# Optimization experiments

Measured on AMD Instinct MI355X. Metric: run time of the kernel, lower is better.

Reference implementation:

```python
import jax, jax.numpy as jnp
from jax import lax
import numpy as np

D_MODEL = 1024
BATCH = 16
SEQ = 2048
DEPTH = 2
DEC_BATCH = 8
DEC_SEQ = 8192

HEAD_DIM = 64
DIL_GROUPS = ((128, 1), (512, 4), (2048, 16))
HEADS_PER_GROUP = 4
N_HEADS_A = HEADS_PER_GROUP * len(DIL_GROUPS)
N_HEADS_B = 8
N_HEADS = N_HEADS_A + N_HEADS_B
WIDTH_A = HEADS_PER_GROUP * HEAD_DIM
WIDTH_B = N_HEADS_B * HEAD_DIM
QKV_WIDTH = 3 * N_HEADS * HEAD_DIM
BLK_A = 64
N_BUCKETS = 32
MAX_DISTANCE = 1024
GRID_W = 64
KH_MAX = 8
KW = 16
QRB = 2
QCB = 16
KCB = 32
D_FF = 4 * D_MODEL
N_MOD = 6
EPS = 1e-6
NEG = -1e30


def rms_norm(x, g):
    xf = x.astype(jnp.float32)
    y = xf * lax.rsqrt(jnp.mean(xf * xf, axis=-1, keepdims=True) + EPS)
    return (y * g.astype(jnp.float32)).astype(x.dtype)


def t5_bucket(rel):
    nb = N_BUCKETS // 2
    max_exact = nb // 2
    ret = (rel > 0).astype(np.int32) * nb
    n = np.abs(rel)
    large = max_exact + (np.log(np.maximum(n, 1) / max_exact) / np.log(MAX_DISTANCE / max_exact) * (nb - max_exact)).astype(np.int32)
    large = np.minimum(large, nb - 1)
    return (ret + np.where(n < max_exact, n, large)).astype(np.int32)


def dilated_group(q, k, v, table, d, half):
    B_, L, H, E = q.shape
    n = L // d
    nb = -(-n // BLK_A)
    n_pad = nb * BLK_A

    def sub(t):
        return t.reshape(B_, n, d, H, E).transpose(0, 2, 1, 3, 4)

    qs = jnp.pad(sub(q), ((0, 0), (0, 0), (0, n_pad - n), (0, 0), (0, 0))).reshape(B_, d, nb, BLK_A, H, E)

    def windows(t):
        tp = jnp.pad(sub(t), ((0, 0), (0, 0), (BLK_A, n_pad - n + BLK_A), (0, 0), (0, 0)))
        tp = tp.reshape(B_, d, nb + 2, BLK_A, H, E)
        return jnp.concatenate([tp[:, :, :-2], tp[:, :, 1:-1], tp[:, :, 2:]], axis=3)

    kw, vw = windows(k), windows(v)
    j = np.arange(3 * BLK_A)[None, :] - BLK_A - np.arange(BLK_A)[:, None]
    bias = jnp.transpose(table[t5_bucket(d * j)], (2, 0, 1)).astype(jnp.float32)
    key_idx = np.arange(nb)[:, None] * BLK_A + np.arange(3 * BLK_A)[None, :] - BLK_A
    mask = (np.abs(j) <= half)[None] & ((key_idx >= 0) & (key_idx < n))[:, None, :]
    s = jnp.einsum('bdiqhe,bdikhe->bdihqk', qs, kw, preferred_element_type=jnp.float32) * (HEAD_DIM ** -0.5) + bias
    s = jnp.where(mask[:, None], s, NEG)
    lse = jax.nn.logsumexp(s, axis=-1)
    p = jnp.exp(s - lse[..., None]).astype(v.dtype)
    o = jnp.einsum('bdihqk,bdikhe->bdiqhe', p, vw).reshape(B_, d, n_pad, H, E)[:, :, :n]
    o = o.transpose(0, 2, 1, 3, 4).reshape(B_, L, H, E)
    lse = lse.transpose(0, 1, 2, 4, 3).reshape(B_, d, n_pad, H)[:, :, :n]
    lse = lse.transpose(0, 2, 1, 3).reshape(B_, L, H)
    return o, lse


def dilated_mixer(q, k, v, table):
    B_, L, _, E = q.shape
    outs, lses = [], []
    for g, (w, d) in enumerate(DIL_GROUPS):
        sl = slice(g * HEADS_PER_GROUP, (g + 1) * HEADS_PER_GROUP)
        o, l = dilated_group(q[:, :, sl], k[:, :, sl], v[:, :, sl], table[:, sl], d, w // (2 * d))
        outs.append(o)
        lses.append(l)
    wts = jax.nn.softmax(jnp.stack(lses, axis=0), axis=0)
    o = jnp.sum(wts[..., None].astype(q.dtype) * jnp.stack(outs, axis=0), axis=0)
    return o.reshape(B_, L, WIDTH_A)


def neighborhood_mixer(q, k, v, rpb):
    B_, L, H, E = q.shape
    rows = L // GRID_W
    kh = min(KH_MAX, rows)
    krb = min(kh + 2, rows)
    n_rb = rows // QRB
    n_cb = GRID_W // QCB
    q_rows = np.arange(n_rb)[:, None] * QRB + np.arange(QRB)[None, :]
    r_start = np.clip(q_rows - kh // 2, 0, rows - kh)
    band = np.clip(np.arange(n_rb) * QRB - kh // 2, 0, rows - krb)
    k_rows = band[:, None] + np.arange(krb)[None, :]
    row_ok = (k_rows[:, None, :] >= r_start[:, :, None]) & (k_rows[:, None, :] < r_start[:, :, None] + kh)
    dr = np.clip(k_rows[:, None, :] - q_rows[:, :, None], 1 - KH_MAX, KH_MAX - 1) + KH_MAX - 1
    q_cols = np.arange(n_cb)[:, None] * QCB + np.arange(QCB)[None, :]
    c_start = np.clip(q_cols - KW // 2, 0, GRID_W - KW)
    k_cols = np.clip(np.arange(n_cb) * QCB - KW // 2, 0, GRID_W - KCB)[:, None] + np.arange(KCB)[None, :]
    col_ok = (k_cols[:, None, :] >= c_start[:, :, None]) & (k_cols[:, None, :] < c_start[:, :, None] + KW)
    dc = np.clip(k_cols[:, None, :] - q_cols[:, :, None], 1 - KW, KW - 1) + KW - 1
    qg = q.reshape(B_, rows, GRID_W, H, E)
    kg = k.reshape(B_, rows, GRID_W, H, E)
    vg = v.reshape(B_, rows, GRID_W, H, E)
    scale = HEAD_DIM ** -0.5

    def block(args):
        a, b0, rok, dri = args
        qb = lax.dynamic_slice_in_dim(qg, a * QRB, QRB, axis=1).reshape(B_, QRB, n_cb, QCB, H, E)
        kb = lax.dynamic_slice_in_dim(kg, b0, krb, axis=1)[:, :, k_cols]
        vb = lax.dynamic_slice_in_dim(vg, b0, krb, axis=1)[:, :, k_cols]
        s = jnp.einsum('bqnchd,bknjhd->bnhqckj', qb, kb, preferred_element_type=jnp.float32) * scale
        bias = rpb[:, dri[None, :, None, :, None], dc[:, None, :, None, :]]
        ok = rok[None, :, None, :, None] & col_ok[:, None, :, None, :]
        s = jnp.where(ok[:, None], s + jnp.moveaxis(bias, 0, 1).astype(jnp.float32), NEG)
        p = jax.nn.softmax(s.reshape(s.shape[:-2] + (krb * KCB,)), axis=-1).reshape(s.shape).astype(v.dtype)
        o = jnp.einsum('bnhqckj,bknjhd->bqnchd', p, vb)
        return o.reshape(B_, QRB, GRID_W, H, E)

    xs = (jnp.arange(n_rb, dtype=jnp.int32), jnp.asarray(band, dtype=jnp.int32), jnp.asarray(row_ok), jnp.asarray(dr, dtype=jnp.int32))
    out = lax.map(block, xs)
    return out.transpose(1, 0, 2, 3, 4, 5).reshape(B_, L, H * E)


def layer(x, c, norm1_g, norm2_g, w_mod, b_mod, w_in, q_norm_g, k_norm_g, rel_bias, rpb, w_gate, b_gate, w_up_a, w_up_b, w_o, w_ff1, w_ff2):
    B_, L, _ = x.shape
    mod = (jax.nn.silu(c) @ w_mod + b_mod)[:, None, :]
    sh1, sc1, g1, sh2, sc2, g2 = jnp.split(mod, N_MOD, axis=-1)
    h = rms_norm(x, norm1_g) * (1 + sc1) + sh1
    qkv = (h @ w_in).reshape(B_, L, 3, N_HEADS, HEAD_DIM)
    q = rms_norm(qkv[:, :, 0], q_norm_g)
    k = rms_norm(qkv[:, :, 1], k_norm_g)
    v = qkv[:, :, 2]
    o_a = dilated_mixer(q[:, :, :N_HEADS_A], k[:, :, :N_HEADS_A], v[:, :, :N_HEADS_A], rel_bias)
    o_b = neighborhood_mixer(q[:, :, N_HEADS_A:], k[:, :, N_HEADS_A:], v[:, :, N_HEADS_A:], rpb)
    gate_a, gate_b = jnp.split(jax.nn.sigmoid(h @ w_gate + b_gate), 2, axis=-1)
    mixed = gate_a * (o_a @ w_up_a) + gate_b * (o_b @ w_up_b)
    x = x + g1 * (mixed @ w_o)
    h2 = rms_norm(x, norm2_g) * (1 + sc2) + sh2
    f = jnp.square(jax.nn.relu(h2 @ w_ff1)) @ w_ff2
    return x + g2 * f


def setup_inputs(seed: int = 0) -> dict:
    key = jax.random.key(seed)
    ks = jax.random.split(key, 20)

    def nrm(k, shape, s):
        return jax.random.normal(k, shape, jnp.float32) * s

    return {
        'x_prompt': nrm(ks[0], (BATCH, SEQ, D_MODEL), 1.0),
        'x_sample': nrm(ks[1], (DEC_BATCH, DEC_SEQ, D_MODEL), 1.0),
        'c_prompt': nrm(ks[2], (BATCH, D_MODEL), 1.0),
        'c_sample': nrm(ks[3], (DEC_BATCH, D_MODEL), 1.0),
        'norm1_g': 1.0 + nrm(ks[4], (DEPTH, D_MODEL), 0.05),
        'norm2_g': 1.0 + nrm(ks[5], (DEPTH, D_MODEL), 0.05),
        'w_mod': nrm(ks[6], (DEPTH, D_MODEL, N_MOD * D_MODEL), 0.5 * D_MODEL ** -0.5),
        'b_mod': nrm(ks[7], (DEPTH, N_MOD * D_MODEL), 0.02),
        'w_in': nrm(ks[8], (DEPTH, D_MODEL, QKV_WIDTH), D_MODEL ** -0.5),
        'q_norm_g': 1.0 + nrm(ks[9], (DEPTH, N_HEADS, HEAD_DIM), 0.05),
        'k_norm_g': 1.0 + nrm(ks[10], (DEPTH, N_HEADS, HEAD_DIM), 0.05),
        'rel_bias': nrm(ks[11], (N_BUCKETS, N_HEADS_A), 0.5),
        'rpb': nrm(ks[12], (DEPTH, N_HEADS_B, 2 * KH_MAX - 1, 2 * KW - 1), 0.5),
        'w_gate': nrm(ks[13], (DEPTH, D_MODEL, 2 * D_MODEL), D_MODEL ** -0.5),
        'b_gate': nrm(ks[14], (DEPTH, 2 * D_MODEL), 0.02),
        'w_up_a': nrm(ks[15], (DEPTH, WIDTH_A, D_MODEL), WIDTH_A ** -0.5),
        'w_up_b': nrm(ks[16], (DEPTH, WIDTH_B, D_MODEL), WIDTH_B ** -0.5),
        'w_o': nrm(ks[17], (DEPTH, D_MODEL, D_MODEL), D_MODEL ** -0.5),
        'w_ff1': nrm(ks[18], (DEPTH, D_MODEL, D_FF), D_MODEL ** -0.5),
        'w_ff2': nrm(ks[19], (DEPTH, D_FF, D_MODEL), D_FF ** -0.5),
    }


def reference(x_prompt, x_sample, c_prompt, c_sample, norm1_g, norm2_g, w_mod, b_mod, w_in, q_norm_g, k_norm_g, rel_bias, rpb, w_gate, b_gate, w_up_a, w_up_b, w_o, w_ff1, w_ff2):
    y_prompt = x_prompt
    y_sample = x_sample
    for l in range(DEPTH):
        y_prompt = layer(y_prompt, c_prompt, norm1_g[l], norm2_g[l], w_mod[l], b_mod[l], w_in[l], q_norm_g[l], k_norm_g[l], rel_bias, rpb[l], w_gate[l], b_gate[l], w_up_a[l], w_up_b[l], w_o[l], w_ff1[l], w_ff2[l])
        y_sample = layer(y_sample, c_sample, norm1_g[l], norm2_g[l], w_mod[l], b_mod[l], w_in[l], q_norm_g[l], k_norm_g[l], rel_bias, rpb[l], w_gate[l], b_gate[l], w_up_a[l], w_up_b[l], w_o[l], w_ff1[l], w_ff2[l])
    return (y_prompt, y_sample)
```

## Files before the change

kernel.hip:

```cpp
#include <hip/hip_runtime.h>
#include <hip/hip_cooperative_groups.h>
#include <cstdio>
#include <cstdint>
namespace cg = cooperative_groups;
namespace pg8 {
#define PG8_LAS __attribute__((address_space(3)))
typedef unsigned short bf16_t;
typedef short bf16x8 __attribute__((ext_vector_type(8)));
typedef float f32x4 __attribute__((ext_vector_type(4)));
typedef unsigned u32x4 __attribute__((ext_vector_type(4)));
constexpr int BM = 256, BK = 64, HALF = 128, HTB = HALF * BK * 2  , STAGE_BYTES = 8 * HTB, NXCD = 8, WGM = 8;

__host__ __device__ __forceinline__ int lds_byte(int r, int c) { const int st = (r >> 4) * 2 + (c >> 5), rr = r & 15, cc = c & 31, ob = rr * 64 + cc * 2; return st * 1024 + (ob ^ (((ob >> 9) & 1) << 5)); }
__host__ __device__ __forceinline__ void stage_rc(int b, int& R, int& C) { const int st = b / 1024, sb = b % 1024, swz = sb ^ (((sb >> 9) & 1) << 5); R = (st >> 1) * 16 + swz / 64; C = (st & 1) * 32 + (swz % 64) / 2; }
__host__ __device__ __forceinline__ int perm32(int rho) { const int n = rho >> 4, i = rho & 15; return 8 * (i >> 2) + 4 * n + (i & 3); }

struct Unit { int pm, pn; };
struct Gemm { const bf16_t* A; const bf16_t* Bt; int M, N, K; };

struct StaticOrder {
    int nM, nN, nwg, G, c;
    __host__ __device__ void init(int M, int N, int G_, int c_) { nM = M / BM; nN = N / BM; nwg = nM * nN; G = G_; c = c_; }
    __host__ __device__ bool next(int i, Unit& u) const {
        const long L = (long)i * G + c; if (L >= nwg) return false;
// ... 391 lines not shown
        const int row0 = u.pm * 256 + wr * 64 + fr, col0 = u.pn * 256 + wc * 32 + 4 * fq;
        const int b = batch_of(m0 + u.pm * 256);
        const float* gp = gmod + (size_t)b * NMOD + col0; const float* scp = scm + (size_t)b * NMOD + col0; const float* ngp = ng + col0;
        f32x4 gv[2][2];
#pragma unroll
        for (int bj = 0; bj < 2; ++bj)
#pragma unroll
            for (int n = 0; n < 2; ++n) gv[bj][n] = *(const f32x4*)(gp + bj * 128 + n * 16);
#pragma unroll
        for (int ai = 0; ai < 2; ++ai)
#pragma unroll
            for (int m = 0; m < 4; ++m) {
                const int row = row0 + ai * 128 + m * 16;
                const size_t off = (size_t)row * DM + col0;
                float ss = 0.f;
#pragma unroll
                for (int bj = 0; bj < 2; ++bj)
#pragma unroll
                    for (int n = 0; n < 2; ++n) {
                        const f32x4 xv = *(const f32x4*)(xin + off + bj * 128 + n * 16);
                        const f32x4 o = xv + gv[bj][n] * acc[ai][bj][m][n];
                        *(f32x4*)(out + off + bj * 128 + n * 16) = o;
                        ss += (o[0] * o[0] + o[1] * o[1]) + (o[2] * o[2] + o[3] * o[3]);
                        const f32x4 cs = *(const f32x4*)(ngp + bj * 128 + n * 16) * (1.0f + *(const f32x4*)(scp + bj * 128 + n * 16));
                        const f32x4 y = o * cs;
                        u32x2 w; w.x = cvtpk(y[0], y[1]); w.y = cvtpk(y[2], y[3]);
                        *(u32x2*)(XS + off + bj * 128 + n * 16) = w;
                    }
                ss += __shfl_xor(ss, 16); ss += __shfl_xor(ss, 32);
                if (fq == 0) ssqp[(size_t)row * 16 + u.pn * 4 + wc] = ss;
                asm volatile("" ::: "memory");
            }
    }
};
struct EpiF1N {
    static constexpr bool PERM = true, AFTER_DRAIN = false; static constexpr int MIDK = 0;
    bf16_t* U; const float* ssqp; const float* bias; int m0;
    __device__ __forceinline__ void operator()(const pg8::f32x4 (&acc)[2][2][4][2], const pg8::Unit& u, int wr, int wc, int fr, int fq) const {
        const int row0 = u.pm * 256 + wr * 64 + fr, col0 = u.pn * 256 + wc * 32 + 8 * fq;
        const float* bp = bias + (size_t)batch_of(m0 + u.pm * 256) * DFF + col0;
        f32x4 bv[2][2];
#pragma unroll
        for (int bj = 0; bj < 2; ++bj)
#pragma unroll
            for (int n = 0; n < 2; ++n) bv[bj][n] = *(const f32x4*)(bp + bj * 128 + n * 4);
#pragma unroll
        for (int ai = 0; ai < 2; ++ai)
#pragma unroll
            for (int m = 0; m < 4; ++m) {
                const int row = row0 + ai * 128 + m * 16;
                const f32x4* sp = (const f32x4*)(ssqp + (size_t)row * 16);
                const f32x4 s4 = (sp[0] + sp[1]) + (sp[2] + sp[3]);
                const float rs = __builtin_amdgcn_rsqf(((s4[0] + s4[1]) + (s4[2] + s4[3])) * (1.0f / DM) + EPS);
                bf16_t* rowp = U + (size_t)row * DFF + col0;
#pragma unroll
                for (int bj = 0; bj < 2; ++bj) {
                    f32x4 v0 = acc[ai][bj][m][0] * rs + bv[bj][0], v1 = acc[ai][bj][m][1] * rs + bv[bj][1];
#pragma unroll
                    for (int e = 0; e < 4; ++e) { const float a = fmaxf(v0[e], 0.f), b = fmaxf(v1[e], 0.f); v0[e] = a * a; v1[e] = b * b; }
                    u32x4 w; w.x = cvtpk(v0[0], v0[1]); w.y = cvtpk(v0[2], v0[3]); w.z = cvtpk(v1[0], v1[1]); w.w = cvtpk(v1[2], v1[3]);
                    *(u32x4*)(rowp + bj * 128) = w;
                }
                asm volatile("" ::: "memory");
            }
    }
};
struct EpiF1 {
    static constexpr bool PERM = true, AFTER_DRAIN = false; static constexpr int MIDK = 0;
    bf16_t* U; int ldc;
    __device__ __forceinline__ void operator()(const pg8::f32x4 (&acc)[2][2][4][2], const pg8::Unit& u, int wr, int wc, int fr, int fq) const {
        const int row0 = u.pm * 256 + wr * 64 + fr, col0 = u.pn * 256 + wc * 32 + 8 * fq;
        const __amdgpu_buffer_rsrc_t rs = __builtin_amdgcn_make_buffer_rsrc((void*)U, (short)0, (int)0x10000000, 0x00020000);
#pragma unroll
        for (int ai = 0; ai < 2; ++ai)
#pragma unroll
            for (int m = 0; m < 4; ++m) {
                const unsigned roff = (unsigned)(((row0 + ai * 128 + m * 16) * ldc + col0) * 2);
#pragma unroll
                for (int bj = 0; bj < 2; ++bj) {
                    f32x4 v0 = acc[ai][bj][m][0], v1 = acc[ai][bj][m][1];
#pragma unroll
                    for (int e = 0; e < 4; ++e) { const float a = fmaxf(v0[e], 0.f), b = fmaxf(v1[e], 0.f); v0[e] = a * a; v1[e] = b * b; }
                    u32x4 w; w.x = cvtpk(v0[0], v0[1]); w.y = cvtpk(v0[2], v0[3]); w.z = cvtpk(v1[0], v1[1]); w.w = cvtpk(v1[2], v1[3]);
                    __builtin_amdgcn_raw_buffer_store_b128(w, rs, roff + bj * 256, 0,   16);
                }
            }
    }
};

struct Args {
    const float *x_prompt, *x_sample, *c_prompt, *c_sample, *norm1_g, *norm2_g, *w_mod, *b_mod, *w_in, *q_norm_g, *k_norm_g, *rel_bias, *rpb, *w_gate, *b_gate,
        *w_up_a, *w_up_b, *w_o, *w_ff1, *w_ff2;
    float* out; unsigned char* ws;
};

__device__ __forceinline__ float wave_sum(float v) {
#pragma unroll
    for (int o = 1; o < 64; o <<= 1) v += __shfl_xor(v, o);
    return v;
}
__device__ __forceinline__ unsigned f2bf(float f) { unsigned u = __builtin_bit_cast(unsigned, f); return (u + 0x7fffu + ((u >> 16) & 1u)) >> 16; }
__device__ __forceinline__ unsigned pk2(float lo, float hi) { return f2bf(lo) | (f2bf(hi) << 16); }

__device__ __forceinline__ void transpose_item(const float* src, int ldn, bf16_t* dst, int K, LAS float* scr, int lane) {
#pragma unroll 8
    for (int i = 0; i < 32; ++i) { const int kk = 2 * i + (lane >> 5); scr[kk * 33 + (lane & 31)] = src[(size_t)kk * ldn + (lane & 31)]; }
    asm volatile("s_waitcnt lgkmcnt(0)" ::: "memory");
    const int c = lane & 7;
#pragma unroll
    for (int j = 0; j < 4; ++j) { const int n = (lane >> 3) + 8 * j; const LAS float* s = scr + (8 * c) * 33 + n;
        u32x4 o; o.x = pk2(s[0 * 33], s[1 * 33]); o.y = pk2(s[2 * 33], s[3 * 33]); o.z = pk2(s[4 * 33], s[5 * 33]); o.w = pk2(s[6 * 33], s[7 * 33]);
        *(u32x4*)(dst + (size_t)n * K + 8 * c) = o; }
    asm volatile("s_waitcnt lgkmcnt(0)" ::: "memory");
}

__device__ __forceinline__ void gemv24_task(const LAS float* cs, const float* wp  , size_t ldw, float* outp  , size_t ldo, const float* badd, int lane) {
    const int ks = lane >> 4;
    float acc[24];
#pragma unroll
    for (int b = 0; b < 24; ++b) acc[b] = 0.f;
#pragma unroll 1
    for (int i0 = 0; i0 < 256; i0 += 16) {
        float wv[16];
#pragma unroll
        for (int ii = 0; ii < 16; ++ii) wv[ii] = wp[(size_t)(4 * (i0 + ii) + ks) * ldw];
#pragma unroll
        for (int ii = 0; ii < 16; ++ii) {
            const int k = 4 * (i0 + ii) + ks; const float w = wv[ii];
            const LAS f32x4* c4 = (const LAS f32x4*)(cs + k * 24);
#pragma unroll
            for (int j = 0; j < 6; ++j) { const f32x4 v = c4[j]; acc[4 * j + 0] += w * v[0]; acc[4 * j + 1] += w * v[1]; acc[4 * j + 2] += w * v[2]; acc[4 * j + 3] += w * v[3]; }
        }
    }
#pragma unroll
    for (int b = 0; b < 24; ++b) { acc[b] += __shfl_xor(acc[b], 16); acc[b] += __shfl_xor(acc[b], 32); }
    if (ks == 0) {
        const float bm = badd ? *badd : 0.f;
#pragma unroll
        for (int b = 0; b < 24; ++b) outp[(size_t)b * ldo] = acc[b] + bm;
    }
}
__device__ __forceinline__ void phase0(const Args& a, LAS unsigned char* lds, int tid, int lane, int wave, int gw, int NGW, int part) {
    float* mod = (float*)(a.ws + WS_MOD);
    bf16_t* W = (bf16_t*)(a.ws + WS_W);
    if (part == 0 || part == 2) {
    LAS float* cs = (LAS float*)lds;
    for (int idx = tid; idx < 24 * 1024; idx += NTHREADS) {
        const int b = idx >> 10, k = idx & 1023;
        const float c = b < 16 ? a.c_prompt[b * 1024 + k] : a.c_sample[(b - 16) * 1024 + k];
        cs[k * 24 + b] = c / (1.0f + __expf(-c));
    }
    __syncthreads();
    for (int t = blockIdx.x + gridDim.x * wave; t < 768; t += NGW) {
        const int l = t / 384, cb = t % 384, col = cb * 16 + (lane & 15);
        gemv24_task(cs, a.w_mod + (size_t)l * 1024 * NMOD + col, NMOD, mod + (size_t)l * 24 * NMOD + col, NMOD, a.b_mod + l * NMOD + col, lane);
    }
    if (part == 0) return;
    __syncthreads();
    }
    if (part == 1) {
    {
        LAS float* cs = (LAS float*)lds;
        const int kind = blockIdx.x % 3, bi = blockIdx.x / 3, nb3 = (gridDim.x - kind + 2) / 3;
        const float* vsrc = (kind < 2) ? mod + (size_t)(kind * 24) * NMOD + 3072 : mod + (size_t)24 * NMOD;
        for (int idx = tid; idx < 24 * 1024; idx += NTHREADS) { const int b = idx >> 10, k = idx & 1023; cs[k * 24 + b] = vsrc[(size_t)b * NMOD + k]; }
        __syncthreads();
        if (kind < 2) {
// ... 130 lines not shown
        }
}

__device__ __forceinline__ int t5_bucket(int rel) {
    const int n = rel < 0 ? -rel : rel;
    int v = n;
    if (n >= 8) v = 8 + (n >= 15) + (n >= 27) + (n >= 50) + (n >= 91) + (n >= 166) + (n >= 305) + (n >= 559);
    return (rel > 0 ? 16 : 0) + v;
}

__device__ __forceinline__ void dilated_item(const bf16_t* qkv, bf16_t* OA, float* Oacc, float* Lacc, const float* rel_bias, int s0, int L, int t0, int hh,
                                             LAS unsigned char* wlds, int wave, int lane) {
    LAS float* tbl = (LAS float*)(wlds + WL_TBL);
    const int r32 = lane & 31, hi = lane >> 5;
#pragma unroll 1
    for (int g = 2; g >= 0; --g) {
        const int d = 1 << (2 * g), head = 4 * g + hh, n = L / d;
#pragma unroll
        for (int i = 0; i < 3; ++i) { const int idx = lane + 64 * i, j = idx - 96; const bool ok = (j >= -64) && (j <= 64);
            tbl[idx] = ok ? rel_bias[t5_bucket(d * j) * 12 + head] * LOG2E : NEGB; }
#pragma unroll 1
        for (int tt = 0; tt < 2; ++tt) {
            const int ti = 2 * wave + tt;
            int r, jb;
            if (g == 2) { r = ti; jb = 0; } else if (g == 1) { r = ti & 3; jb = ti >> 2; } else { r = 0; jb = ti; }
            const int p0 = t0 / d + 32 * jb;
            const int qrow = s0 + (p0 + r32) * d + r;
            bf16x8 qf[4]; q_load(qf, qkv, qrow, head, lane);
            f32x16 o[2];
#pragma unroll
            for (int rr = 0; rr < 16; ++rr) { o[0][rr] = 0.f; o[1][rr] = 0.f; }
            float lsum = 0.f;
            int kt_lo = -2, kt_hi = 2;
            if (p0 + 32 * kt_lo < 0) kt_lo = -(p0 / 32);
            if (p0 + 32 * kt_hi >= n) kt_hi = (n - p0) / 32 - 1;
            const int ntile = kt_hi - kt_lo + 1;
            KV2 nx;
            pair_load(nx, qkv, s0 + r * n + p0 + 32 * kt_lo, 32, 1, head, ntile < 2 ? ntile : 2, lane);
            pair_stage(nx, wlds, ntile < 2 ? ntile : 2, lane);
    __builtin_amdgcn_s_waitcnt(0);
            __builtin_amdgcn_s_waitcnt(0);
#pragma unroll 1
            for (int tb = 0; tb < ntile; tb += 2) {
                const int nsub = (ntile - tb) < 2 ? (ntile - tb) : 2, nnext = (ntile - tb - 2) < 2 ? (ntile - tb - 2) : 2;
                if (nnext > 0) pair_load(nx, qkv, s0 + r * n + p0 + 32 * (kt_lo + tb + 2), 32, 1, head, nnext, lane);
#pragma unroll
                for (int sub = 0; sub < 2; ++sub) if (sub < nsub) {
                    const int bbase = 32 * (kt_lo + tb + sub) - r32 + 96 + 4 * hi;
                    sub_compute(o, lsum, qf, wlds, sub, lane, [&](int rr) { return tbl[bbase + crow(rr)]; });
                }
                if (nnext > 0) pair_stage(nx, wlds, nnext, lane);
            }
            float lt = lsum + __shfl_xor(lsum, 32);
            float* oa = Oacc + (size_t)qrow * 256 + hh * 64 + 4 * hi;
            if (g != 2) {
#pragma unroll
                for (int dt = 0; dt < 2; ++dt)
#pragma unroll
                    for (int q4 = 0; q4 < 4; ++q4) { const f32x4 pv = *(const f32x4*)(oa + 32 * dt + 8 * q4);
                        o[dt][4 * q4 + 0] += pv[0]; o[dt][4 * q4 + 1] += pv[1]; o[dt][4 * q4 + 2] += pv[2]; o[dt][4 * q4 + 3] += pv[3]; }
                lt += Lacc[(size_t)qrow * 4 + hh];
            }
            if (g != 0) {
#pragma unroll
                for (int dt = 0; dt < 2; ++dt)
#pragma unroll
                    for (int q4 = 0; q4 < 4; ++q4) *(f32x4*)(oa + 32 * dt + 8 * q4) = (f32x4){o[dt][4 * q4 + 0], o[dt][4 * q4 + 1], o[dt][4 * q4 + 2], o[dt][4 * q4 + 3]};
                if (hi == 0) Lacc[(size_t)qrow * 4 + hh] = lt;
            } else {
                const float inv = 1.0f / lt;
                bf16_t* op = OA + (size_t)qrow * 768 + 512 + hh * 64 + 4 * hi;
#pragma unroll
                for (int dt = 0; dt < 2; ++dt)
#pragma unroll
                    for (int q4 = 0; q4 < 4; ++q4) { u32x2 w; w.x = cvtpk(o[dt][4 * q4 + 0] * inv, o[dt][4 * q4 + 1] * inv); w.y = cvtpk(o[dt][4 * q4 + 2] * inv, o[dt][4 * q4 + 3] * inv);
                        *(u32x2*)(op + 32 * dt + 8 * q4) = w; }
            }
        }
        asm volatile("s_waitcnt vmcnt(0) lgkmcnt(0)" ::: "memory");
        __syncthreads();
    }
}

template <class BiasF>
__device__ __forceinline__ void row_compute(f32x16 (&o)[2], float& lsum, const bf16x8 (&qf)[4], const LAS unsigned char* kb, const LAS unsigned char* vb, const BiasF& bias) {
    bf16x8 kf[4];
#pragma unroll
    for (int d0 = 0; d0 < 4; ++d0) kf[d0] = *(const LAS bf16x8*)(kb + d0 * 32);
    f32x16 s;
#pragma unroll
    for (int r = 0; r < 16; ++r) s[r] = 0.f;
#pragma unroll
    for (int d0 = 0; d0 < 4; ++d0) s = __builtin_amdgcn_mfma_f32_32x32x16_bf16(kf[d0], qf[d0], s, 0, 0, 0);
    float ps = 0.f;
#pragma unroll
    for (int r = 0; r < 16; ++r) { const float e = __builtin_amdgcn_exp2f(s[r] + bias(r)); s[r] = e; ps += e; }
    lsum += ps;
    bf16x8 pf[2];
#pragma unroll
    for (int si = 0; si < 2; ++si) { u32x4 w; w.x = cvtpk(s[8 * si + 0], s[8 * si + 1]); w.y = cvtpk(s[8 * si + 2], s[8 * si + 3]); w.z = cvtpk(s[8 * si + 4], s[8 * si + 5]); w.w = cvtpk(s[8 * si + 6], s[8 * si + 7]);
        pf[si] = __builtin_bit_cast(bf16x8, w); }
#pragma unroll
    for (int dt = 0; dt < 2; ++dt)
#pragma unroll
        for (int si = 0; si < 2; ++si) {
            const s16x4 lo = vtr(vb + dt * 4096 + si * 1024), hi4 = vtr(vb + dt * 4096 + si * 1024 + 512);
            const bf16x8 vf = {lo[0], lo[1], lo[2], lo[3], hi4[0], hi4[1], hi4[2], hi4[3]};
            o[dt] = __builtin_amdgcn_mfma_f32_32x32x16_bf16(vf, pf[si], o[dt], 0, 0, 0);
        }
}

__device__ __forceinline__ void nb_item(const bf16_t* qkv, bf16_t* OB, const float* rpb_lh  , int s0, int L, int tq0, int hb,
                                        LAS unsigned char* lds, int wave, int lane) {
    LAS float* tbl = (LAS float*)(lds + wave * WL_BYTES + WL_TBL);
    const int r32 = lane & 31, hi = lane >> 5, head = 12 + hb, tid = wave * 64 + lane;
#pragma unroll
    for (int i = 0; i < 8; ++i) { const int e = lane + 64 * i, dr = e >> 5, dc = e & 31; tbl[e] = (dr < 15 && dc < 31) ? rpb_lh[dr * 31 + dc] * LOG2E : NEGB; }
    const int rows = L >> 6, rmax = rows - 8;
    const int a0 = tq0 >> 7, a = a0 + (wave >> 2), nblk = wave & 3;
    int kc0 = 16 * nblk - 8; kc0 = kc0 < 0 ? 0 : (kc0 > 32 ? 32 : kc0);
    const int qrowg = 2 * a + (r32 >> 4), qcol = 16 * nblk + (r32 & 15);
    int r_start = qrowg - 4; r_start = r_start < 0 ? 0 : (r_start > rmax ? rmax : r_start);
    int c_start = qcol - 8; c_start = c_start < 0 ? 0 : (c_start > 48 ? 48 : c_start);
    int wlo = 2 * a - 4; wlo = wlo < 0 ? 0 : (wlo > rmax ? rmax : wlo);
    int whi = 2 * a - 3; whi = (whi < 0 ? 0 : (whi > rmax ? rmax : whi)) + 7;
    int blo = 2 * a0 - 4; blo = blo < 0 ? 0 : (blo > rmax ? rmax : blo);
    int bhi = 2 * a0 - 1; bhi = (bhi < 0 ? 0 : (bhi > rmax ? rmax : bhi)) + 7;
    const int nrow = bhi - blo + 1;
    const int qrow = s0 + qrowg * 64 + qcol;
    int coff[16];
#pragma unroll
    for (int rr = 0; rr < 16; ++rr) { const int kcol = kc0 + crow(rr) + 4 * hi; coff[rr] = ((unsigned)(kcol - c_start) < 16u) ? (kcol - qcol + 15) : 31; }
    bf16x8 qf[4]; q_load(qf, qkv, qrow, head, lane);
    f32x16 o[2];
#pragma unroll
    for (int rr = 0; rr < 16; ++rr) { o[0][rr] = 0.f; o[1][rr] = 0.f; }
    float lsum = 0.f;
    const bf16_t* gsrc = qkv + (size_t)MC * NQ + ((size_t)head * MC + s0 + (tid >> 3)) * KVROW + (tid & 7) * 8;
    const int kdst = WL_K + (tid >> 3) * KSTR + (tid & 7) * 16, vdst = ((tid & 7) >> 2) * 4096 + (tid >> 3) * 64 + (tid & 3) * 16;
    const int kfo = WL_K + (kc0 + r32) * KSTR + hi * 16;
    const int vro = (kc0 + 4 * hi + ((lane & 15) >> 2)) * 64 + ((lane >> 4) & 1) * 32 + (lane & 3) * 8;
    bf16x8 pk; u32x4 pv;
    { const bf16_t* g = gsrc + (size_t)blo * 64 * KVROW; pk = *(const bf16x8*)g; pv = *(const u32x4*)(g + 64); }
    *(LAS bf16x8*)(lds + kdst) = pk; *(LAS u32x4*)(lds + vdst) = pv;
    if (nrow > 1) { const bf16_t* g = gsrc + (size_t)(blo + 1) * 64 * KVROW; pk = *(const bf16x8*)g; pv = *(const u32x4*)(g + 64); }
#pragma unroll 1
    for (int t = 0; t < nrow; ++t) {
        const int sl = t % 3, sn = (t + 1) % 3;
        if (t + 1 < nrow) { *(LAS bf16x8*)(lds + sn * WL_BYTES + kdst) = pk; *(LAS u32x4*)(lds + sn * WL_BYTES + vdst) = pv; }
        __syncthreads();
        if (t + 2 < nrow) { const bf16_t* g = gsrc + (size_t)(blo + t + 2) * 64 * KVROW; pk = *(const bf16x8*)g; pv = *(const u32x4*)(g + 64); }
        const int krow = blo + t;
        if (krow >= wlo && krow <= whi) {
            const bool row_ok = (krow >= r_start) && (krow < r_start + 8);
            const LAS float* trow = tbl + (row_ok ? (krow - qrowg + 7) : 15) * 32;
            row_compute(o, lsum, qf, lds + sl * WL_BYTES + kfo, lds + sl * WL_BYTES + vro, [&](int rr) { return trow[coff[rr]]; });
        }
    }
    const float lt = lsum + __shfl_xor(lsum, 32);
    const float inv = 1.0f / lt;
    bf16_t* op = OB + (size_t)qrow * 768 + hb * 64 + 4 * hi;
#pragma unroll
    for (int dt = 0; dt < 2; ++dt)
#pragma unroll
        for (int q4 = 0; q4 < 4; ++q4) { u32x2 w; w.x = cvtpk(o[dt][4 * q4 + 0] * inv, o[dt][4 * q4 + 1] * inv); w.y = cvtpk(o[dt][4 * q4 + 2] * inv, o[dt][4 * q4 + 3] * inv);
            *(u32x2*)(op + 32 * dt + 8 * q4) = w; }
    __syncthreads();
}

__device__ __forceinline__ void attn_phase(const Args& a, int l, int m0, LAS unsigned char* lds, int wave, int lane) {
    asm volatile("" : "+v"(lane));
    const bf16_t* qkv = (const bf16_t*)(a.ws + WS_QKV);
    bf16_t* OA = (bf16_t*)(a.ws + WS_OA); bf16_t* OB = OA;
    float* Oacc = (float*)(a.ws + WS_OACC); float* Lacc = (float*)(a.ws + WS_LACC);
    LAS unsigned char* wlds = lds + wave * WL_BYTES;
    constexpr int NHEAVY = (MC / 512) * 4, NLIGHT = (MC / 256) * 8;
#pragma unroll 1
    for (int it = blockIdx.x; it < NHEAVY + NLIGHT; it += gridDim.x) {
        if (it < NHEAVY) {
            const int hh = it & 3, span = it >> 2, grow = m0 + span * 512;
            int sstart, L;
            if (grow < MP) { sstart = grow & ~2047; L = 2048; } else { sstart = MP + ((grow - MP) & ~8191); L = 8192; }
#ifndef SKIP_HEAVY
            dilated_item(qkv, OA, Oacc, Lacc, a.rel_bias, sstart - m0, L, grow - sstart, hh, wlds, wave, lane);
#endif
        } else {
            const int j = it - NHEAVY, hb = j & 7, grow = m0 + (j >> 3) * 256;
            int sstart, L;
            if (grow < MP) { sstart = grow & ~2047; L = 2048; } else { sstart = MP + ((grow - MP) & ~8191); L = 8192; }
#ifndef SKIP_LIGHT
            nb_item(qkv, OB, a.rpb + (size_t)(l * 8 + hb) * (15 * 31), sstart - m0, L, grow - sstart, hb, lds, wave, lane);
#endif
        }
    }
}

#define RLX_AGENT __ATOMIC_RELAXED, __HIP_MEMORY_SCOPE_AGENT
#define XB_TMO      128
#define XB_XCNT(j)  (256  + 64 * (j))
#define XB_XSUB(j)  (1280 + 64 * (j))
#define XB_XGEN(j)  (2304 + 64 * (j))
#define XB_TOP      3328
#define XB_TOPGEN   3392
#define XCD_BAR_WORDS 3456
#define XB_SPIN_CAP (1u << 18)

__device__ __forceinline__ unsigned xb_ld(unsigned* p)              { return __hip_atomic_load(p, __ATOMIC_RELAXED, __HIP_MEMORY_SCOPE_AGENT); }
__device__ __forceinline__ unsigned xb_add(unsigned* p, unsigned v) { return __hip_atomic_fetch_add(p, v, __ATOMIC_RELAXED, __HIP_MEMORY_SCOPE_AGENT); }
__device__ __forceinline__ unsigned xb_xcc_id() { return (unsigned)__builtin_amdgcn_s_getreg((3 << 11) | 20) & 0xFu; }
#define XB_SPIN(cond, bar) do { unsigned _sp = 0; while (cond) { __builtin_amdgcn_s_sleep(1); \
    if ((++_sp & 255u) == 0u) { if (xb_ld(&(bar)[XB_TMO])) break; if (_sp > XB_SPIN_CAP) { atomicAdd(&(bar)[XB_TMO], 1u); break; } } } } while (0)

struct XcdBarrier {
    unsigned* bar; unsigned x;
    volatile LAS unsigned* st;
};

__device__ __forceinline__ XcdBarrier xcd_barrier_post(unsigned* bar, volatile LAS unsigned* st) {
    XcdBarrier b; b.bar = bar; b.x = xb_xcc_id(); b.st = st;
    if (threadIdx.x == 0) (void)xb_add(&bar[XB_XCNT(b.x)], 1u);
    return b;
}
__device__ __forceinline__ void xcd_barrier_complete(unsigned* bar, unsigned x, unsigned& nloc, unsigned& nx) {
    const unsigned G = gridDim.x * gridDim.y * gridDim.z;
    unsigned sum, cnt, mine, sp = 0u;
    for (;;) {
        sum = 0u; cnt = 0u; mine = 0u;
#pragma unroll
        for (unsigned j = 0; j < 16; ++j) { const unsigned c = xb_ld(&bar[XB_XCNT(j)]); sum += c; cnt += (c > 0u) ? 1u : 0u; mine = (j == x) ? c : mine; }
        if (sum == G) break;
        __builtin_amdgcn_s_sleep(1);
        if ((++sp & 255u) == 0u) { if (xb_ld(&bar[XB_TMO])) break; if (sp > XB_SPIN_CAP) { atomicAdd(&bar[XB_TMO], 1u); break; } }
    }
    nloc = mine > 0u ? mine : 1u; nx = cnt > 0u ? cnt : 1u;
}

__device__ __forceinline__ void xcd_barrier(const XcdBarrier& b) {
    asm volatile("s_waitcnt vmcnt(0)" ::: "memory");
    __syncthreads();
    if (threadIdx.x == 0) {
        unsigned* bar = b.bar;
        __builtin_amdgcn_s_waitcnt(0);
        unsigned nloc = b.st[0], nx = b.st[1];
        if (nloc == 0u) { xcd_barrier_complete(bar, b.x, nloc, nx); b.st[0] = nloc; b.st[1] = nx; }
        const unsigned old = xb_add(&bar[XB_XSUB(b.x)], 1u);
        const unsigned gen = old / nloc;
        if (old + 1u == (gen + 1u) * nloc) {
            __builtin_amdgcn_fence(__ATOMIC_RELEASE, "agent");
            asm volatile("s_waitcnt vmcnt(0)" ::: "memory");
            const unsigned og = xb_add(&bar[XB_TOP], 1u);
            const unsigned tg = og / nx;
            if (og + 1u == (tg + 1u) * nx) xb_add(&bar[XB_TOPGEN], 1u);
            else XB_SPIN(xb_ld(&bar[XB_TOPGEN]) == tg, bar);
            __builtin_amdgcn_fence(__ATOMIC_ACQUIRE, "agent");
            xb_add(&bar[XB_XGEN(b.x)], 1u);
            asm volatile("s_waitcnt vmcnt(0)" ::: "memory");
        } else {
            XB_SPIN(xb_ld(&bar[XB_XGEN(b.x)]) == gen, bar);
            __builtin_amdgcn_fence(__ATOMIC_ACQUIRE, "agent");
            asm volatile("s_waitcnt vmcnt(0)" ::: "memory");
        }
    }
    __syncthreads();
}

#ifndef WO_MUL
#define WO_MUL 1.0f
#endif
#ifndef F2_MUL
#define F2_MUL 1.0f
#endif
#define GEMM_PHASE(EPI, Aptr, Bptr, Nn, Kk, Eobj) do { int K_ = (Kk); asm volatile("" : "+s"(K_)); pg8::Gemm g_{(const pg8::bf16_t*)(Aptr), (const pg8::bf16_t*)(Bptr), MC, (Nn), K_}; pg8::StaticOrder S_; S_.init(MC, (Nn), (int)gridDim.x, (int)blockIdx.x); \
        pg8::gemm_phase<EPI, pg8::StaticOrder, true, true>(lds, g_, S_, (Eobj)); } while (0)

// ... 80 lines not shown
```

Measured before the change: 8.200 ms.

## Make neighborhood attention per-wave with private KV staging and no block barriers

The neighborhood-attention item changes from a block-cooperative triple-buffered KV stream, which needed a __syncthreads per key row, to per-wave processing. Each wave loads only its own clamped band of key rows into its private LDS slice, in pairs, using the pair_load/pair_stage/sub_compute helpers shared with the dilated path. This removes block-wide barriers and the computation on rows a wave does not need, at the cost of duplicated global loads across waves that share rows. Separately, the FFN epilogue's buffer store cache-policy bits change from 16 to 18.

Measured after the change: 8.067 ms (median of 2 runs). About the same (-1.6%).

```diff
diff --git a/kernel.hip b/kernel.hip
--- a/kernel.hip
+++ b/kernel.hip
@@ -497,7 +497,7 @@
 #pragma unroll
                     for (int e = 0; e < 4; ++e) { const float a = fmaxf(v0[e], 0.f), b = fmaxf(v1[e], 0.f); v0[e] = a * a; v1[e] = b * b; }
                     u32x4 w; w.x = cvtpk(v0[0], v0[1]); w.y = cvtpk(v0[2], v0[3]); w.z = cvtpk(v1[0], v1[1]); w.w = cvtpk(v1[2], v1[3]);
-                    __builtin_amdgcn_raw_buffer_store_b128(w, rs, roff + bj * 256, 0,   16);
+                    __builtin_amdgcn_raw_buffer_store_b128(w, rs, roff + bj * 256, 0,   18);
                 }
             }
     }
@@ -794,51 +794,23 @@
     }
 }
 
-template <class BiasF>
-__device__ __forceinline__ void row_compute(f32x16 (&o)[2], float& lsum, const bf16x8 (&qf)[4], const LAS unsigned char* kb, const LAS unsigned char* vb, const BiasF& bias) {
-    bf16x8 kf[4];
-#pragma unroll
-    for (int d0 = 0; d0 < 4; ++d0) kf[d0] = *(const LAS bf16x8*)(kb + d0 * 32);
-    f32x16 s;
-#pragma unroll
-    for (int r = 0; r < 16; ++r) s[r] = 0.f;
-#pragma unroll
-    for (int d0 = 0; d0 < 4; ++d0) s = __builtin_amdgcn_mfma_f32_32x32x16_bf16(kf[d0], qf[d0], s, 0, 0, 0);
-    float ps = 0.f;
-#pragma unroll
-    for (int r = 0; r < 16; ++r) { const float e = __builtin_amdgcn_exp2f(s[r] + bias(r)); s[r] = e; ps += e; }
-    lsum += ps;
-    bf16x8 pf[2];
-#pragma unroll
-    for (int si = 0; si < 2; ++si) { u32x4 w; w.x = cvtpk(s[8 * si + 0], s[8 * si + 1]); w.y = cvtpk(s[8 * si + 2], s[8 * si + 3]); w.z = cvtpk(s[8 * si + 4], s[8 * si + 5]); w.w = cvtpk(s[8 * si + 6], s[8 * si + 7]);
-        pf[si] = __builtin_bit_cast(bf16x8, w); }
-#pragma unroll
-    for (int dt = 0; dt < 2; ++dt)
-#pragma unroll
-        for (int si = 0; si < 2; ++si) {
-            const s16x4 lo = vtr(vb + dt * 4096 + si * 1024), hi4 = vtr(vb + dt * 4096 + si * 1024 + 512);
-            const bf16x8 vf = {lo[0], lo[1], lo[2], lo[3], hi4[0], hi4[1], hi4[2], hi4[3]};
-            o[dt] = __builtin_amdgcn_mfma_f32_32x32x16_bf16(vf, pf[si], o[dt], 0, 0, 0);
-        }
-}
-
 __device__ __forceinline__ void nb_item(const bf16_t* qkv, bf16_t* OB, const float* rpb_lh  , int s0, int L, int tq0, int hb,
-                                        LAS unsigned char* lds, int wave, int lane) {
-    LAS float* tbl = (LAS float*)(lds + wave * WL_BYTES + WL_TBL);
-    const int r32 = lane & 31, hi = lane >> 5, head = 12 + hb, tid = wave * 64 + lane;
+                                        LAS unsigned char* wlds, int wave, int lane) {
+    LAS float* tbl = (LAS float*)(wlds + WL_TBL);
+    const int r32 = lane & 31, hi = lane >> 5, head = 12 + hb;
 #pragma unroll
     for (int i = 0; i < 8; ++i) { const int e = lane + 64 * i, dr = e >> 5, dc = e & 31; tbl[e] = (dr < 15 && dc < 31) ? rpb_lh[dr * 31 + dc] * LOG2E : NEGB; }
-    const int rows = L >> 6, rmax = rows - 8;
-    const int a0 = tq0 >> 7, a = a0 + (wave >> 2), nblk = wave & 3;
+    const int rows = L >> 6;
+    const int a = (tq0 >> 7) + (wave >> 2), nblk = wave & 3;
+    int band = 2 * a - 4; band = band < 0 ? 0 : (band > rows - 10 ? rows - 10 : band);
     int kc0 = 16 * nblk - 8; kc0 = kc0 < 0 ? 0 : (kc0 > 32 ? 32 : kc0);
     const int qrowg = 2 * a + (r32 >> 4), qcol = 16 * nblk + (r32 & 15);
-    int r_start = qrowg - 4; r_start = r_start < 0 ? 0 : (r_start > rmax ? rmax : r_start);
+    int r_start = qrowg - 4; r_start = r_start < 0 ? 0 : (r_start > rows - 8 ? rows - 8 : r_start);
     int c_start = qcol - 8; c_start = c_start < 0 ? 0 : (c_start > 48 ? 48 : c_start);
-    int wlo = 2 * a - 4; wlo = wlo < 0 ? 0 : (wlo > rmax ? rmax : wlo);
-    int whi = 2 * a - 3; whi = (whi < 0 ? 0 : (whi > rmax ? rmax : whi)) + 7;
-    int blo = 2 * a0 - 4; blo = blo < 0 ? 0 : (blo > rmax ? rmax : blo);
-    int bhi = 2 * a0 - 1; bhi = (bhi < 0 ? 0 : (bhi > rmax ? rmax : bhi)) + 7;
-    const int nrow = bhi - blo + 1;
+    int rs0 = 2 * a - 4; rs0 = rs0 < 0 ? 0 : (rs0 > rows - 8 ? rows - 8 : rs0);
+    int rs1 = 2 * a - 3; rs1 = rs1 < 0 ? 0 : (rs1 > rows - 8 ? rows - 8 : rs1);
+    int kr_lo = rs0 - band, kr_hi = rs1 + 7 - band;
+    kr_lo = kr_lo < 0 ? 0 : kr_lo; kr_hi = kr_hi > 9 ? 9 : kr_hi;
     const int qrow = s0 + qrowg * 64 + qcol;
     int coff[16];
 #pragma unroll
@@ -848,26 +820,23 @@
 #pragma unroll
     for (int rr = 0; rr < 16; ++rr) { o[0][rr] = 0.f; o[1][rr] = 0.f; }
     float lsum = 0.f;
-    const bf16_t* gsrc = qkv + (size_t)MC * NQ + ((size_t)head * MC + s0 + (tid >> 3)) * KVROW + (tid & 7) * 8;
-    const int kdst = WL_K + (tid >> 3) * KSTR + (tid & 7) * 16, vdst = ((tid & 7) >> 2) * 4096 + (tid >> 3) * 64 + (tid & 3) * 16;
-    const int kfo = WL_K + (kc0 + r32) * KSTR + hi * 16;
-    const int vro = (kc0 + 4 * hi + ((lane & 15) >> 2)) * 64 + ((lane >> 4) & 1) * 32 + (lane & 3) * 8;
-    bf16x8 pk; u32x4 pv;
-    { const bf16_t* g = gsrc + (size_t)blo * 64 * KVROW; pk = *(const bf16x8*)g; pv = *(const u32x4*)(g + 64); }
-    *(LAS bf16x8*)(lds + kdst) = pk; *(LAS u32x4*)(lds + vdst) = pv;
-    if (nrow > 1) { const bf16_t* g = gsrc + (size_t)(blo + 1) * 64 * KVROW; pk = *(const bf16x8*)g; pv = *(const u32x4*)(g + 64); }
+    const int ntile = kr_hi - kr_lo + 1;
+    KV2 nx;
+    pair_load(nx, qkv, s0 + (band + kr_lo) * 64 + kc0, 64, 1, head, ntile < 2 ? ntile : 2, lane);
+    pair_stage(nx, wlds, ntile < 2 ? ntile : 2, lane);
+    __builtin_amdgcn_s_waitcnt(0);
 #pragma unroll 1
-    for (int t = 0; t < nrow; ++t) {
-        const int sl = t % 3, sn = (t + 1) % 3;
-        if (t + 1 < nrow) { *(LAS bf16x8*)(lds + sn * WL_BYTES + kdst) = pk; *(LAS u32x4*)(lds + sn * WL_BYTES + vdst) = pv; }
-        __syncthreads();
-        if (t + 2 < nrow) { const bf16_t* g = gsrc + (size_t)(blo + t + 2) * 64 * KVROW; pk = *(const bf16x8*)g; pv = *(const u32x4*)(g + 64); }
-        const int krow = blo + t;
-        if (krow >= wlo && krow <= whi) {
+    for (int tb = 0; tb < ntile; tb += 2) {
+        const int nsub = (ntile - tb) < 2 ? (ntile - tb) : 2, nnext = (ntile - tb - 2) < 2 ? (ntile - tb - 2) : 2;
+        if (nnext > 0) pair_load(nx, qkv, s0 + (band + kr_lo + tb + 2) * 64 + kc0, 64, 1, head, nnext, lane);
+#pragma unroll
+        for (int sub = 0; sub < 2; ++sub) if (sub < nsub) {
+            const int krow = band + kr_lo + tb + sub;
             const bool row_ok = (krow >= r_start) && (krow < r_start + 8);
             const LAS float* trow = tbl + (row_ok ? (krow - qrowg + 7) : 15) * 32;
-            row_compute(o, lsum, qf, lds + sl * WL_BYTES + kfo, lds + sl * WL_BYTES + vro, [&](int rr) { return trow[coff[rr]]; });
-        }
+            sub_compute(o, lsum, qf, wlds, sub, lane, [&](int rr) { return trow[coff[rr]]; });
+        }
+        if (nnext > 0) pair_stage(nx, wlds, nnext, lane);
     }
     const float lt = lsum + __shfl_xor(lsum, 32);
     const float inv = 1.0f / lt;
@@ -877,7 +846,7 @@
 #pragma unroll
         for (int q4 = 0; q4 < 4; ++q4) { u32x2 w; w.x = cvtpk(o[dt][4 * q4 + 0] * inv, o[dt][4 * q4 + 1] * inv); w.y = cvtpk(o[dt][4 * q4 + 2] * inv, o[dt][4 * q4 + 3] * inv);
             *(u32x2*)(op + 32 * dt + 8 * q4) = w; }
-    __syncthreads();
+    asm volatile("s_waitcnt lgkmcnt(0)" ::: "memory");
 }
 
 __device__ __forceinline__ void attn_phase(const Args& a, int l, int m0, LAS unsigned char* lds, int wave, int lane) {
@@ -901,7 +870,7 @@
             int sstart, L;
             if (grow < MP) { sstart = grow & ~2047; L = 2048; } else { sstart = MP + ((grow - MP) & ~8191); L = 8192; }
 #ifndef SKIP_LIGHT
-            nb_item(qkv, OB, a.rpb + (size_t)(l * 8 + hb) * (15 * 31), sstart - m0, L, grow - sstart, hb, lds, wave, lane);
+            nb_item(qkv, OB, a.rpb + (size_t)(l * 8 + hb) * (15 * 31), sstart - m0, L, grow - sstart, hb, wlds, wave, lane);
 #endif
         }
     }
```
